# Kernel tuning notes

Measured on AMD Instinct MI355X. Metric: run time of the kernel, lower is better.

## Reference

```python
"""Hybrid diffusion / flow-matching backbone: 4 interleaved layers over latent tokens with an un-noised context prefix.

Layer i uses token mixer (i mod 2): 0 -> chunked gMLP spatial gating unit, 1 -> bidirectional S5 diagonal SSM.
Every token mixer is followed by a dense SwiGLU FFN. Every sub-layer is pre-normalised with RMSNorm and modulated
adaLN-style (shift, scale, gate) from SiLU(c) for latent tokens and from SiLU(c_ctx) for context tokens, using the
same per-layer linear map. Context tokens pass through the same layer weights and read only context tokens; latent
S5 scans start from the final context scan state of their own direction.

Inputs:  x (BATCH, SEQ, D_MODEL), c (BATCH, D_MODEL), ctx (BATCH, CTX_LEN, D_MODEL), c_ctx (D_MODEL,), weights.
Output:  latent stream (BATCH, SEQ, D_MODEL) after the final RMSNorm.
"""
import math
import jax
import jax.numpy as jnp
from jax import lax

D_MODEL = 2048
BATCH = 2
SEQ = 8192
DEPTH = 4

GRID_W = 64
CTX_LEN = 256
N_MIXERS = 2
CHUNK = 128
GM_WIDTH = 2 * D_MODEL
GM_HEADS = 16
GM_HEAD_DIM = GM_WIDTH // GM_HEADS
S5_WIDTH = D_MODEL
S5_GROUP = 16
S5_GROUPS = S5_WIDTH // S5_GROUP
S5_STATE = 64
FFN_HIDDEN = -(-8 * D_MODEL // (3 * 256)) * 256
N_GM_LAYERS = (DEPTH + 1) // 2
N_S5_LAYERS = DEPTH // 2
EPS = 1e-6


def rmsnorm(x, g):
    xf = x.astype(jnp.float32)
    y = xf * lax.rsqrt(jnp.mean(xf * xf, axis=-1, keepdims=True) + EPS)
    return (y * g.astype(jnp.float32)).astype(x.dtype)


def layernorm(x, g, b):
    xf = x.astype(jnp.float32)
    mu = jnp.mean(xf, axis=-1, keepdims=True)
    xc = xf - mu
    var = jnp.mean(xc * xc, axis=-1, keepdims=True)
    y = xc * lax.rsqrt(var + EPS) * g.astype(jnp.float32) + b.astype(jnp.float32)
    return y.astype(x.dtype)


def adaln(cond, w, b):
    m = jax.nn.silu(cond) @ w + b
    return jnp.split(m, 6, axis=-1)


def modulate(h, shift, scale):
    return h * (1 + scale) + shift


def sincos_2d(L):
    """Fixed 2D sin-cos absolute embedding of the latent grid, (L, D_MODEL)."""
    rows = L // GRID_W
    r, col = jnp.meshgrid(jnp.arange(rows, dtype=jnp.float32),
                          jnp.arange(GRID_W, dtype=jnp.float32), indexing='ij')
    r = r.reshape(-1)
    col = col.reshape(-1)
    q = D_MODEL // 4
    omega = 1.0 / (10000.0 ** (jnp.arange(q, dtype=jnp.float32) / q))

    def emb(p):
        ang = p[:, None] * omega[None, :]
        return jnp.concatenate([jnp.sin(ang), jnp.cos(ang)], axis=-1)

    return jnp.concatenate([emb(r), emb(col)], axis=-1)


def swiglu(h, w1, w3, w2):
    return (jax.nn.silu(h @ w1) * (h @ w3)) @ w2


def gmlp_mixer(h, w_in, ln_g, ln_b, w_s, b_s, w_out):
    """Chunked spatial gating unit: u * (W_s v + b), W_s per head group over CHUNK positions (bidirectional)."""
    bsz, L, _ = h.shape
    z = jax.nn.gelu(h @ w_in)
    u, v = jnp.split(z, 2, axis=-1)
    v = layernorm(v, ln_g, ln_b)
    n_chunks = L // CHUNK
    vc = v.reshape(bsz, n_chunks, CHUNK, GM_HEADS, GM_HEAD_DIM)
    s = jnp.einsum('hij,bcjhd->bcihd', w_s, vc) + b_s.T[None, None, :, :, None]
    return (u * s.reshape(bsz, L, GM_WIDTH)) @ w_out


def s5_discretize(a_re, a_im, log_dt, b_re, b_im):
    """Zero-order hold: A_bar = exp(dt A), B_bar = (A_bar - 1) / A * B. Per-group step size."""
    A = lax.complex(a_re.astype(jnp.float32), a_im.astype(jnp.float32))
    dt = jnp.exp(log_dt.astype(jnp.float32))[:, None]
    dtA = A * dt
    a_bar = jnp.exp(dtA)
    Bm = lax.complex(b_re.astype(jnp.float32), b_im.astype(jnp.float32))
    b_bar = ((a_bar - 1) / A)[..., None] * Bm
    return (dtA, a_bar, b_bar)


def _linrec_combine(e1, e2):
    a1, b1 = e1
    a2, b2 = e2
    return a1 * a2, a2 * b1 + b2


def s5_scan(u, h0, dtA, a_bar, b_bar, c_re, c_im, emit):
    """One-direction S5 scan. u (B, L, G, Q) float32, h0 (B, G, P) complex64.
    Associative scan over positions within CHUNK-sized blocks, state carried between blocks.
    Returns (Re(C h) of shape (B, L, G, Q) or None, final state (B, G, P))."""
    bsz, L = u.shape[0], u.shape[1]
    n_chunks = L // CHUNK
    uc = jnp.moveaxis(u.reshape(bsz, n_chunks, CHUNK, S5_GROUPS, S5_GROUP), 1, 0)
    decay = jnp.exp(jnp.arange(1, CHUNK + 1, dtype=jnp.float32)[:, None, None] * dtA)
    br, bi = jnp.real(b_bar), jnp.imag(b_bar)
    cr, ci = c_re.astype(jnp.float32), c_im.astype(jnp.float32)

    def body(h, uk):
        bu = lax.complex(jnp.einsum('gpq,btgq->btgp', br, uk),
                         jnp.einsum('gpq,btgq->btgp', bi, uk))
        a = jnp.broadcast_to(a_bar, bu.shape)
        _, hs = lax.associative_scan(_linrec_combine, (a, bu), axis=1)
        hs = hs + decay * h[:, None]
        y = (jnp.einsum('gqp,btgp->btgq', cr, jnp.real(hs))
             - jnp.einsum('gqp,btgp->btgq', ci, jnp.imag(hs))) if emit else None
        return hs[:, -1], y

    h_final, ys = lax.scan(body, h0, uc)
    y = jnp.moveaxis(ys, 0, 1).reshape(bsz, L, S5_GROUPS, S5_GROUP) if emit else None
    return y, h_final


def s5_readout(y_fwd, y_bwd, u, d, w_glu, dtype):
    """Sum of directions + D*u, then GELU and full GLU output projection."""
    y = y_fwd + y_bwd + u * d.astype(jnp.float32).reshape(S5_GROUPS, S5_GROUP)
    z = jax.nn.gelu(y.reshape(y.shape[0], y.shape[1], S5_WIDTH)).astype(dtype)
    a, g = jnp.split(z @ w_glu, 2, axis=-1)
    return a * jax.nn.sigmoid(g)


def s5_mixer(hl, hc, w_in, a_re, a_im, log_dt, b_re, b_im, c_re, c_im, d, w_glu, ctx_out):
    """Bidirectional S5 over context (alone) and latent (initialised from context final states).
    hl (B, L, D), hc (B, CTX_LEN, D). Per-direction params indexed [0]=forward, [1]=backward."""
    dirs = [s5_discretize(a_re[k], a_im[k], log_dt[k], b_re[k], b_im[k]) + (c_re[k], c_im[k])
            for k in range(2)]

    def proj(h):
        return (h @ w_in).astype(jnp.float32).reshape(h.shape[0], h.shape[1], S5_GROUPS, S5_GROUP)

    uc = proj(hc)
    ul = proj(hl)
    h0 = jnp.zeros((hc.shape[0], S5_GROUPS, S5_STATE), jnp.complex64)
    y_cf, h_cf = s5_scan(uc, h0, *dirs[0], ctx_out)
    y_cb, h_cb = s5_scan(uc[:, ::-1], h0, *dirs[1], ctx_out)
    y_lf, _ = s5_scan(ul, h_cf, *dirs[0], True)
    y_lb, _ = s5_scan(ul[:, ::-1], h_cb, *dirs[1], True)
    out_l = s5_readout(y_lf, y_lb[:, ::-1], ul, d, w_glu, hl.dtype)
    out_c = s5_readout(y_cf, y_cb[:, ::-1], uc, d, w_glu, hc.dtype) if ctx_out else None
    return out_l, out_c


def setup_inputs(seed: int = 0) -> dict:
    key = jax.random.key(seed)
    ks = jax.random.split(key, 32)
    f32 = jnp.float32
    D, F, EA, EB = D_MODEL, FFN_HIDDEN, GM_WIDTH, S5_WIDTH
    G, P, Q = S5_GROUPS, S5_STATE, S5_GROUP
    nrm = lambda k, shape, s: jax.random.normal(k, shape, f32) * s
    a_im = jnp.broadcast_to(math.pi * jnp.arange(P, dtype=f32), (N_S5_LAYERS, 2, G, P))
    return {
        "x": nrm(ks[0], (BATCH, SEQ, D), 1.0),
        "c": nrm(ks[1], (BATCH, D), 1.0),
        "ctx": nrm(ks[2], (BATCH, CTX_LEN, D), 1.0),
        "c_ctx": nrm(ks[3], (D,), 1.0),
        "ada_w": nrm(ks[4], (DEPTH, D, 6 * D), 0.5 * D ** -0.5),
        "ada_b": nrm(ks[5], (DEPTH, 6 * D), 0.01),
        "norm1_g": 1.0 + nrm(ks[6], (DEPTH, D), 0.02),
        "norm2_g": 1.0 + nrm(ks[7], (DEPTH, D), 0.02),
        "ffn_w1": nrm(ks[8], (DEPTH, D, F), D ** -0.5),
        "ffn_w3": nrm(ks[9], (DEPTH, D, F), D ** -0.5),
        "ffn_w2": nrm(ks[10], (DEPTH, F, D), F ** -0.5),
        "gm_w_in": nrm(ks[11], (N_GM_LAYERS, D, 2 * EA), D ** -0.5),
        "gm_ln_g": 1.0 + nrm(ks[12], (N_GM_LAYERS, EA), 0.02),
        "gm_ln_b": nrm(ks[13], (N_GM_LAYERS, EA), 0.02),
        "gm_w_s": nrm(ks[14], (N_GM_LAYERS, GM_HEADS, CHUNK, CHUNK), CHUNK ** -0.5),
        "gm_b_s": 1.0 + nrm(ks[15], (N_GM_LAYERS, GM_HEADS, CHUNK), 0.1),
        "gm_w_out": nrm(ks[16], (N_GM_LAYERS, EA, D), EA ** -0.5),
        "s5_w_in": nrm(ks[17], (N_S5_LAYERS, D, EB), D ** -0.5),
        "s5_a_re": -0.5 * jnp.exp(nrm(ks[18], (N_S5_LAYERS, 2, G, P), 0.05)),
        "s5_a_im": a_im,
        "s5_log_dt": jax.random.uniform(ks[19], (N_S5_LAYERS, 2, G), f32,
                                        math.log(1e-3), math.log(1e-1)),
        "s5_b_re": nrm(ks[20], (N_S5_LAYERS, 2, G, P, Q), (2 * Q) ** -0.5),
        "s5_b_im": nrm(ks[21], (N_S5_LAYERS, 2, G, P, Q), (2 * Q) ** -0.5),
        "s5_c_re": nrm(ks[22], (N_S5_LAYERS, 2, G, Q, P), P ** -0.5),
        "s5_c_im": nrm(ks[23], (N_S5_LAYERS, 2, G, Q, P), P ** -0.5),
        "s5_d": nrm(ks[24], (N_S5_LAYERS, EB), 1.0),
        "s5_w_glu": nrm(ks[25], (N_S5_LAYERS, EB, 2 * D), EB ** -0.5),
        "final_g": 1.0 + nrm(ks[26], (D,), 0.02),
    }


def reference(x, c, ctx, c_ctx, ada_w, ada_b, norm1_g, norm2_g, ffn_w1, ffn_w3, ffn_w2,
              gm_w_in, gm_ln_g, gm_ln_b, gm_w_s, gm_b_s, gm_w_out,
              s5_w_in, s5_a_re, s5_a_im, s5_log_dt, s5_b_re, s5_b_im, s5_c_re, s5_c_im, s5_d, s5_w_glu,
              final_g):
    L = x.shape[1]
    h = x + sincos_2d(L).astype(x.dtype)[None]
    hc = ctx
    s5_layers = [i for i in range(DEPTH) if i % N_MIXERS == 1]
    last_s5 = s5_layers[-1] if s5_layers else -1
    cond_l = c[:, None, :]
    cond_c = c_ctx[None, None, :]
    for i in range(DEPTH):
        ctx_read = i <= last_s5
        ctx_carry = i < last_s5
        j = i // N_MIXERS
        sh1, sc1, g1, sh2, sc2, g2 = adaln(cond_l, ada_w[i], ada_b[i])
        hin = modulate(rmsnorm(h, norm1_g[i]), sh1, sc1)
        if ctx_read:
            csh1, csc1, cg1, csh2, csc2, cg2 = adaln(cond_c, ada_w[i], ada_b[i])
            cin = modulate(rmsnorm(hc, norm1_g[i]), csh1, csc1)
        if i % N_MIXERS == 0:
            gm = (gm_w_in[j], gm_ln_g[j], gm_ln_b[j], gm_w_s[j], gm_b_s[j], gm_w_out[j])
            h = h + g1 * gmlp_mixer(hin, *gm)
            if ctx_carry:
                hc = hc + cg1 * gmlp_mixer(cin, *gm)
        else:
            out_l, out_c = s5_mixer(hin, cin, s5_w_in[j], s5_a_re[j], s5_a_im[j], s5_log_dt[j],
                                    s5_b_re[j], s5_b_im[j], s5_c_re[j], s5_c_im[j], s5_d[j],
                                    s5_w_glu[j], ctx_carry)
            h = h + g1 * out_l
            if ctx_carry:
                hc = hc + cg1 * out_c
        h = h + g2 * swiglu(modulate(rmsnorm(h, norm2_g[i]), sh2, sc2), ffn_w1[i], ffn_w3[i], ffn_w2[i])
        if ctx_carry:
            hc = hc + cg2 * swiglu(modulate(rmsnorm(hc, norm2_g[i]), csh2, csc2),
                                   ffn_w1[i], ffn_w3[i], ffn_w2[i])
    return rmsnorm(h, final_g)
```

## Files before the change

kernel.hip:

```cpp
#include <hip/hip_runtime.h>
#include <cstdio>
#include <cstdint>
namespace pg8 {
#define PG8_LAS __attribute__((address_space(3)))
typedef unsigned short bf16_t;
typedef short bf16x8 __attribute__((ext_vector_type(8)));
typedef float f32x4 __attribute__((ext_vector_type(4)));
typedef unsigned u32x4 __attribute__((ext_vector_type(4)));
constexpr int BM = 256, BK = 64, HALF = 128, HTB = HALF * BK * 2  , STAGE_BYTES = 8 * HTB, NXCD = 8, WGM = 8;

__host__ __device__ __forceinline__ int lds_byte(int r, int c) { const int st = (r >> 4) * 2 + (c >> 5), rr = r & 15, cc = c & 31, ob = rr * 64 + cc * 2; return st * 1024 + (ob ^ (((ob >> 9) & 1) << 5)); }
__host__ __device__ __forceinline__ void stage_rc(int b, int& R, int& C) { const int st = b / 1024, sb = b % 1024, swz = sb ^ (((sb >> 9) & 1) << 5); R = (st >> 1) * 16 + swz / 64; C = (st & 1) * 32 + (swz % 64) / 2; }
__host__ __device__ __forceinline__ int perm32(int rho) { const int n = rho >> 4, i = rho & 15; return 8 * (i >> 2) + 4 * n + (i & 3); }

struct Unit { int pm, pn; int koff; };
struct Gemm { const bf16_t* A; const bf16_t* Bt; int M, N, K; int lda, ldb; };

struct StaticOrder {
    int nM, nN, nwg, G, c;
    __host__ __device__ void init(int M, int N, int G_, int c_) { nM = M / BM; nN = N / BM; nwg = nM * nN; G = G_; c = c_; }
    __host__ __device__ bool next(int i, Unit& u) const {
        const long L = (long)i * G + c; if (L >= nwg) return false;
        int wgid = (int)L; { const int q = nwg / NXCD, r = nwg % NXCD, xcd = wgid % NXCD, off = wgid / NXCD; wgid = (xcd < r ? xcd * (q + 1) : r * (q + 1) + (xcd - r) * q) + off; }
        const int nig = WGM * nN, gid = wgid / nig, fm = gid * WGM, gsz = (nM - fm) < WGM ? (nM - fm) : WGM;
// ... 45 lines not shown
        bf16_t* base = isv ? V : U;
#pragma unroll
        for (int ai = 0; ai < 2; ++ai)
#pragma unroll
            for (int m = 0; m < 4; ++m) { const int row = row0 + ai * HALF + m * 16; bf16_t* rowp = base + (size_t)row * 4096 + col0; float s = 0.f, ss = 0.f;
#pragma unroll
                for (int bj = 0; bj < 2; ++bj) { f32x4 v0 = acc[ai][bj][m][0], v1 = acc[ai][bj][m][1];
#pragma unroll
                    for (int e = 0; e < 4; ++e) { v0[e] = gelu_tanh_f(v0[e]); v1[e] = gelu_tanh_f(v1[e]); s += v0[e] + v1[e]; ss += v0[e] * v0[e] + v1[e] * v1[e]; }
                    u32x4 w; w.x = cvt_pk_bf16(v0[0], v0[1]); w.y = cvt_pk_bf16(v0[2], v0[3]); w.z = cvt_pk_bf16(v1[0], v1[1]); w.w = cvt_pk_bf16(v1[2], v1[3]);
                    *(u32x4*)(rowp + bj * HALF) = w; }
                if (isv) { s += __shfl_xor(s, 16); s += __shfl_xor(s, 32); ss += __shfl_xor(ss, 16); ss += __shfl_xor(ss, 32);
                    if (fq == 0) { f32x2 o; o.x = s; o.y = ss; *(f32x2*)(vstat + ((size_t)row * 64 + (u.pn - 16) * 4 + wc) * 2) = o; } } }
    }
};
struct EpiResid {
    static constexpr bool PERM = false, AFTER_DRAIN = false;
    float* H; const float* gate; int dry;
    __device__ __forceinline__ void operator()(const f32x4 (&acc)[2][2][4][2], const Unit& u, int wr, int wc, int fr, int fq) const {
        if (dry) return;
        const int row0 = u.pm * BM + wr * 64 + fr, col0 = u.pn * BM + wc * 32 + 4 * fq;
        const float* g = gate + row_set(u.pm) * (6 * 2048) + col0;
        f32x4 gv[2][2];
#pragma unroll
        for (int bj = 0; bj < 2; ++bj)
#pragma unroll
            for (int n = 0; n < 2; ++n) gv[bj][n] = *(const f32x4*)(g + bj * HALF + n * 16);
#pragma unroll
        for (int ai = 0; ai < 2; ++ai)
#pragma unroll
            for (int m = 0; m < 4; ++m) { float* rowp = H + (size_t)(row0 + ai * HALF + m * 16) * 2048 + col0;
#pragma unroll
                for (int bj = 0; bj < 2; ++bj)
#pragma unroll
                    for (int n = 0; n < 2; ++n) { f32x4* p = (f32x4*)(rowp + bj * HALF + n * 16); *p = *p + gv[bj][n] * acc[ai][bj][m][n]; } }
    }
};
struct EpiSwiGLU {
    static constexpr bool PERM = true, AFTER_DRAIN = false;
    bf16_t* O;
    __device__ __forceinline__ void operator()(const f32x4 (&acc)[2][2][4][2], const Unit& u, int wr, int wc, int fr, int fq) const {
        const int row0 = u.pm * BM + wr * 64 + fr, col0 = u.pn * HALF + wc * 32 + 8 * fq;
#pragma unroll
        for (int ai = 0; ai < 2; ++ai)
#pragma unroll
            for (int m = 0; m < 4; ++m) { bf16_t* rowp = O + (size_t)(row0 + ai * HALF + m * 16) * 5632 + col0;
                f32x4 a0 = acc[ai][0][m][0], a1 = acc[ai][0][m][1]; const f32x4 b0 = acc[ai][1][m][0], b1 = acc[ai][1][m][1];
#pragma unroll
                for (int e = 0; e < 4; ++e) { a0[e] = silu_f(a0[e]) * b0[e]; a1[e] = silu_f(a1[e]) * b1[e]; }
                u32x4 w; w.x = cvt_pk_bf16(a0[0], a0[1]); w.y = cvt_pk_bf16(a0[2], a0[3]); w.z = cvt_pk_bf16(a1[0], a1[1]); w.w = cvt_pk_bf16(a1[2], a1[3]);
                *(u32x4*)rowp = w; }
    }
};
struct EpiGluResid {
    static constexpr bool PERM = false, AFTER_DRAIN = false;
    float* H; const float* gate; int dry;
    __device__ __forceinline__ void operator()(const f32x4 (&acc)[2][2][4][2], const Unit& u, int wr, int wc, int fr, int fq) const {
        if (dry) return;
        const int row0 = u.pm * BM + wr * 64 + fr, col0 = u.pn * HALF + wc * 32 + 4 * fq;
        const float* g = gate + row_set(u.pm) * (6 * 2048) + col0;
        f32x4 gv[2];
#pragma unroll
        for (int n = 0; n < 2; ++n) gv[n] = *(const f32x4*)(g + n * 16);
#pragma unroll
        for (int ai = 0; ai < 2; ++ai)
#pragma unroll
            for (int m = 0; m < 4; ++m) { float* rowp = H + (size_t)(row0 + ai * HALF + m * 16) * 2048 + col0;
#pragma unroll
                for (int n = 0; n < 2; ++n) { const f32x4 a = acc[ai][0][m][n], gg = acc[ai][1][m][n]; f32x4 o;
#pragma unroll
                    for (int e = 0; e < 4; ++e) o[e] = a[e] * sigmoid_f(gg[e]);
                    f32x4* p = (f32x4*)(rowp + n * 16); *p = *p + gv[n] * o; } }
    }
};

struct GroupOrder {
    int G, c;
    __host__ __device__ void init(int G_, int c_) { G = G_; c = c_; }
    __host__ __device__ bool next(int i, Unit& u) const { const int L = i * G + c; if (L >= 512) return false; u.pm = L; u.pn = L >> 2; u.koff = 0; return true; }
    __device__ __forceinline__ void a_ready(const Unit&) const {}
    __device__ __forceinline__ void done(const Unit&) const {}
};
struct EpiS5In {
    static constexpr bool PERM = true, AFTER_DRAIN = false;
    bf16_t* XL; bf16_t* XC;
    __device__ __forceinline__ void operator()(const f32x4 (&acc)[2][2][4][2], const Unit& u, int wr, int wc, int fr, int fq) const {
        const int row0 = u.pm * BM + wr * 64 + fr;
// ... 394 lines not shown
    bf16* WSB = (bf16*)(a.ws + WS_WSB);
    for (int i = gtid; i < 2 * 16 * 128 * 128; i += ngt) WSB[i] = (bf16)f2bf(a.in[I_GWS][i]);
    f32x2* S5A = (f32x2*)(a.ws + WS_S5A); f32x2* S5B = (f32x2*)(a.ws + WS_S5B);
    for (int i = gtid; i < 2 * 2 * SG * SP; i += ngt) {
        const int lg = i / SP;
        const float dt = expf(a.in[I_SLDT][lg]), are = a.in[I_SARE][i], aim = a.in[I_SAIM][i];
        const float e = expf(dt * are), th = dt * aim, abr = e * cosf(th), abi = e * sinf(th);
        f32x2 ab; ab.x = abr; ab.y = abi; S5A[i] = ab;
        const float nr = abr - 1.0f, ni = abi, den = 1.0f / (are * are + aim * aim);
        const float cr = (nr * are + ni * aim) * den, ci = (ni * are - nr * aim) * den;
        for (int q = 0; q < SQ; ++q) { const float br = a.in[I_SBRE][(size_t)i * SQ + q], bi = a.in[I_SBIM][(size_t)i * SQ + q];
            f32x2 o; o.x = cr * br - ci * bi; o.y = cr * bi + ci * br; S5B[(size_t)i * SQ + q] = o; }
    }
}

template <bool INIT> __device__ __forceinline__ void norm_phase(const Args& a, const float* gain, const float* modl  , int which, int vcu, int G, int nslab = 0, const float* sgate = nullptr, int mrows = M) {
    PHASE_IDS; const int gw = vcu * NWAVES + wave, ngw = G * NWAVES;
    float* H = (float*)(a.ws + WS_H); bf16* XN = (bf16*)(a.ws + WS_XN);
    for (int row = gw; row < mrows; row += ngw) {
        const int set = row < ML ? (row >> 13) : 2;
        GAS f32x4* hr = (GAS f32x4*)(H + (size_t)row * D) + lane;
        f32x4 v[8];
        if (INIT) {
            if (row < ML) {
                const GAS f32x4* xr = (const GAS f32x4*)(a.in[I_X] + (size_t)row * D) + lane;
#pragma unroll
                for (int j = 0; j < 8; ++j) v[j] = xr[64 * j];
                const int t = row & (SEQ - 1); const float pr = (float)(t >> 6), pc = (float)(t & 63);
#pragma unroll
                for (int jj = 0; jj < 2; ++jj)
#pragma unroll
                    for (int e = 0; e < 4; ++e) { const float om = exp2f(-(float)(256 * jj + 4 * lane + e) * (13.287712379549449f / 512.0f));
                        const float ar = pr * om, ac = pc * om;
                        v[0 + jj][e] += sinf(ar); v[2 + jj][e] += cosf(ar); v[4 + jj][e] += sinf(ac); v[6 + jj][e] += cosf(ac); }
            } else {
                const GAS f32x4* xr = (const GAS f32x4*)(a.in[I_CTX] + (size_t)(row - ML) * D) + lane;
#pragma unroll
                for (int j = 0; j < 8; ++j) v[j] = xr[64 * j];
            }
#pragma unroll
            for (int j = 0; j < 8; ++j) hr[64 * j] = v[j];
        } else {
#pragma unroll
            for (int j = 0; j < 8; ++j) v[j] = hr[64 * j];
            if (nslab > 0 && row >= ML) {
                const GAS f32x4* sp = (const GAS f32x4*)((const float*)(a.ws + WS_SLAB) + (size_t)(row - ML) * D) + lane; const GAS f32x4* gp2 = (const GAS f32x4*)sgate + lane;
                f32x4 t[8];
#pragma unroll
                for (int j = 0; j < 8; ++j) t[j] = sp[64 * j];
                for (int s = 1; s < nslab; ++s) {
#pragma unroll
                    for (int j = 0; j < 8; ++j) t[j] += sp[(size_t)s * (512 * D / 4) + 64 * j]; }
#pragma unroll
                for (int j = 0; j < 8; ++j) { v[j] += gp2[64 * j] * t[j]; hr[64 * j] = v[j]; }
            }
        }
        float ss = 0.f;
#pragma unroll
        for (int j = 0; j < 8; ++j) ss += (v[j].x * v[j].x + v[j].y * v[j].y) + (v[j].z * v[j].z + v[j].w * v[j].w);
        const float rinv = 1.0f / sqrtf(wave_sum(ss) * (1.0f / D) + EPS);
        const GAS f32x4* gp = (const GAS f32x4*)gain + lane;
        const GAS f32x4* shp = (const GAS f32x4*)(modl + (size_t)set * 12288 + (which * 3 + 0) * D) + lane;
        const GAS f32x4* scp = (const GAS f32x4*)(modl + (size_t)set * 12288 + (which * 3 + 1) * D) + lane;
        GAS v2u* o8 = (GAS v2u*)(XN + (size_t)row * D) + lane;
#pragma unroll
        for (int j = 0; j < 8; ++j) { const f32x4 g = gp[64 * j], sh = shp[64 * j], sc = scp[64 * j];
            const f32x4 y = v[j] * rinv * g * (1.0f + sc) + sh;
            v2u o; o.x = pk2(y.x, y.y); o.y = pk2(y.z, y.w); o8[64 * j] = o; }
    }
}
__device__ __forceinline__ void final_phase(const Args& a, int vcu, int G) {
    PHASE_IDS; const int gw = vcu * NWAVES + wave, ngw = G * NWAVES;
    const float* H = (const float*)(a.ws + WS_H);
    for (int row = gw; row < ML; row += ngw) {
        const GAS f32x4* hr = (const GAS f32x4*)(H + (size_t)row * D) + lane;
        f32x4 v[8]; float ss = 0.f;
#pragma unroll
        for (int j = 0; j < 8; ++j) { v[j] = hr[64 * j]; ss += (v[j].x * v[j].x + v[j].y * v[j].y) + (v[j].z * v[j].z + v[j].w * v[j].w); }
        const float rinv = 1.0f / sqrtf(wave_sum(ss) * (1.0f / D) + EPS);
        const GAS f32x4* gp = (const GAS f32x4*)a.in[I_FING] + lane;
        GAS f32x4* o = (GAS f32x4*)(a.out + (size_t)row * D) + lane;
#pragma unroll
        for (int j = 0; j < 8; ++j) o[64 * j] = v[j] * rinv * gp[64 * j];
    }
}

__device__ __forceinline__ void sgu_phase(const Args& a, int gl  , LAS unsigned char* lds, int wg, int nwg, int dry) {
    PHASE_IDS;
    bf16* ZU = (bf16*)(a.ws + WS_ZU); const bf16* ZV = (const bf16*)(a.ws + WS_ZV); const float* VSTAT = (const float*)(a.ws + WS_VSTAT);
    const bf16* WSB = (const bf16*)(a.ws + WS_WSB) + (size_t)gl * 16 * 128 * 128;
    const float* bs = a.in[I_GBS] + gl * 16 * 128; const float* lng = a.in[I_GLNG] + gl * EA; const float* lnb = a.in[I_GLNB] + gl * EA;
    LAS f32x2* st = (LAS f32x2*)lds;
    const int n = lane & 31, h = lane >> 5;
    for (int unit = wg; unit < NCHUNK * NH; unit += nwg) {
        const int c = unit / NH, hd = unit % NH, r0 = c * CHUNK;
        { const int j = tid >> 2, part = tid & 3; const GAS f32x4* p = (const GAS f32x4*)(VSTAT + ((size_t)(r0 + j) * 64 + part * 16) * 2);
          float s = 0.f, ss = 0.f;
#pragma unroll
// ... 177 lines not shown
            const float sr = __builtin_bit_cast(float, arr[j] << 16), si = __builtin_bit_cast(float, arr[j] & 0xffff0000u); \
            const float nr = a16.x * hr - a16.y * hi + sr, ni = a16.x * hi + a16.y * hr + si; hr = nr; hi = ni; } } while (0)
        S5_LOAD(0, b0); S5_LOAD(1, b1); S5_LOAD(2, b2);
#pragma unroll 1
        for (int it = 0; it < 11; ++it) { const int bi = 3 * it;
            S5_PROC(bi, b0);     if (bi + 3 < 33) S5_LOAD(bi + 3, b0);
            S5_PROC(bi + 1, b1); if (bi + 4 < 33) S5_LOAD(bi + 4, b1);
            S5_PROC(bi + 2, b2); if (bi + 5 < 33) S5_LOAD(bi + 5, b2);
        }
#undef S5_CIDX
#undef S5_LOAD
#undef S5_PROC
    }
}

#ifndef MK_ONE_LAUNCH
#define MK_ONE_LAUNCH 1
#endif
constexpr int N_PHASES = 2 + 2 * 16;

__global__ void __launch_bounds__(NTHR, 2) fwd_kernel(Args args) {
    extern __shared__ __attribute__((aligned(16))) unsigned char lds_raw[];
    LAS unsigned char* lds = (LAS unsigned char*)lds_raw;
    const int tid = threadIdx.x;
    const int G = gridDim.x, bx = blockIdx.x;
    const int vcu = (G % 8 == 0) ? (bx % 8) * (G / 8) + bx / 8 : bx;
    unsigned char* ws = args.ws;
    volatile LAS unsigned* MISC = (volatile LAS unsigned*)(lds + MISC_OFF);
    for (int u = tid; u < (LDS_BYTES - LDSCTL_OFF) / 4; u += NTHR) ((LAS unsigned*)(lds + LDSCTL_OFF))[u] = 0u;
    __syncthreads();
    const int lo = args.ph_lo, hi = args.ph_hi;
    XcdBarrier bar; bar.bar = (unsigned*)(ws + WS_CTL) + CW_BAR; bar.x = 0; bar.st = nullptr;
    if (hi - lo > 1) bar = xcd_barrier_post((unsigned*)(ws + WS_CTL) + CW_BAR, MISC + 8);
#define RUN(k) (lo <= (k) && (k) < hi)
#ifndef PROBE_MASK
#define PROBE_MASK 0
#endif
#define REP(kind) for (int rep = 0, nrep = 1 + ((PROBE_MASK >> (kind)) & 1); rep < nrep; ++rep)
#ifndef PROBE_WET
#define PROBE_WET 0
#endif
#define GATE(p) ((PROBE_WET && rep) ? (const float*)(ws + WS_CTL + 512 * 1024) : (p))
#define DRY (PROBE_WET ? 0 : rep)
#define REPSYNC() do { if (rep + 1 < nrep) __syncthreads(); } while (0)
#define SEAM(k) do { if (RUN(k) && RUN((k) + 1)) { xcd_barrier(bar); if ((PROBE_MASK >> 12) & 1) xcd_barrier(bar); } } while (0)
    float* H = (float*)(ws + WS_H); pg8::bf16_t* XN = (pg8::bf16_t*)(ws + WS_XN);
    const float* MOD = (const float*)(ws + WS_MOD);

#ifndef NO_PRO
    if (RUN(0)) REP(0) {
        adaln_items(args, lds, vcu, G);
        transpose_items(args, lds, vcu, G);
        small_prologue(args, vcu, G);
#if !S5_NAIVE
        __syncthreads();
        s5_precompute(args, lds, vcu, G);
#endif
        REPSYNC();
    }
#endif
    SEAM(0);
    if (RUN(1)) REP(1) norm_phase<true>(args, args.in[I_N1G], MOD, 0, vcu, G);
    SEAM(1);

#ifdef UNROLL_LP
#pragma unroll
#else
#pragma unroll 1
#endif
    for (int lp = 0; lp < 2; ++lp) {
        const int pb = 2 + lp * 16;
        {
            const int layer = 2 * lp; const float* modl = MOD + (size_t)layer * 3 * 12288;
            if (RUN(pb + 0)) { REP(2) {
                pg8::Gemm g{XN, (const pg8::bf16_t*)(ws + WS_WGIN) + (size_t)lp * 8192 * 2048, M, 8192, D}; pg8::StaticOrder S; S.init(M, 8192, G, bx);
                pg8::EpiG1 E{(pg8::bf16_t*)(ws + WS_ZU), (pg8::bf16_t*)(ws + WS_ZV), (float*)(ws + WS_VSTAT)};
                pg8::gemm_phase<pg8::EpiG1, pg8::StaticOrder, true, true>(lds + RING_OFF, g, S, E);
                REPSYNC(); }
            }
            SEAM(pb + 0);
            #ifndef NO_SGU
            if (RUN(pb + 1)) REP(3) sgu_phase(args, lp, lds, bx, G, rep);
#endif
            SEAM(pb + 1);
            if (RUN(pb + 2)) { REP(4) {
                pg8::Gemm g{(const pg8::bf16_t*)(ws + WS_ZU), (const pg8::bf16_t*)(ws + WS_WGOUT) + (size_t)lp * 2048 * 4096, ML, D, EA}; pg8::StaticOrder S; S.init(ML, D, G, bx);
                pg8::EpiResid E{H, GATE(modl + 2 * D), DRY};
                pg8::gemm_phase<pg8::EpiResid, pg8::StaticOrder, true, true>(lds + RING_OFF, g, S, E);
                __syncthreads();
                pg8::Gemm gc{(const pg8::bf16_t*)(ws + WS_ZU), (const pg8::bf16_t*)(ws + WS_WGOUT) + (size_t)lp * 2048 * 4096, M, D, 512, EA, EA}; pg8::SliceOrder SS; SS.init(G, bx, 8, 512);
                pg8::EpiSlab ES{(float*)(ws + WS_SLAB), 1024};
                pg8::gemm_phase<pg8::EpiSlab, pg8::SliceOrder, true, true>(lds + RING_OFF, gc, SS, ES);
                REPSYNC(); }
            }
            SEAM(pb + 2);
            if (RUN(pb + 3)) REP(1) norm_phase<false>(args, args.in[I_N2G] + layer * D, modl, 1, vcu, G, rep ? 0 : 8, modl + 2 * 12288 + 2 * D);
            SEAM(pb + 3);
            if (RUN(pb + 4)) { REP(5) {
                pg8::Gemm g{XN, (const pg8::bf16_t*)(ws + WS_WF13) + (size_t)layer * 11264 * 2048, M, 2 * FF, D}; pg8::StaticOrder S; S.init(M, 2 * FF, G, bx);
                pg8::EpiSwiGLU E{(pg8::bf16_t*)(ws + WS_HID)};
                pg8::gemm_phase<pg8::EpiSwiGLU, pg8::StaticOrder, true, true>(lds + RING_OFF, g, S, E);
                REPSYNC(); }
            }
            SEAM(pb + 4);
            if (RUN(pb + 5)) { REP(6) {
                pg8::Gemm g{(const pg8::bf16_t*)(ws + WS_HID), (const pg8::bf16_t*)(ws + WS_WF2) + (size_t)layer * 2048 * 5632, ML, D, FF}; pg8::StaticOrder S; S.init(ML, D, G, bx);
                pg8::EpiResid E{H, GATE(modl + 5 * D), DRY};
                pg8::gemm_phase<pg8::EpiResid, pg8::StaticOrder, true, true>(lds + RING_OFF, g, S, E);
                if (true) { __syncthreads();
                pg8::Gemm gc{(const pg8::bf16_t*)(ws + WS_HID), (const pg8::bf16_t*)(ws + WS_WF2) + (size_t)layer * 2048 * 5632, M, D, 512, FF, FF}; pg8::SliceOrder SS; SS.init(G, bx, 11, 512);
                pg8::EpiSlab ES{(float*)(ws + WS_SLAB), 1024};
                pg8::gemm_phase<pg8::EpiSlab, pg8::SliceOrder, true, true>(lds + RING_OFF, gc, SS, ES); }
                REPSYNC(); }
            }
            SEAM(pb + 5);
            if (RUN(pb + 6)) REP(1) norm_phase<false>(args, args.in[I_N1G] + (layer + 1) * D, modl + 3 * 12288, 0, vcu, G, rep ? 0 : 11, modl + 2 * 12288 + 5 * D);
            SEAM(pb + 6);
        }
        {
            const int layer = 2 * lp + 1; const float* modl = MOD + (size_t)layer * 3 * 12288; const int ps = pb + 7;
            const int Mrows = lp == 0 ? M : ML;
#if S5_NAIVE
            if (RUN(ps + 0)) {
                pg8::Gemm g{XN, (const pg8::bf16_t*)(ws + WS_WSIN) + (size_t)lp * 2048 * 2048, M, D, D}; pg8::StaticOrder S; S.init(M, D, G, bx);
                pg8::EpiPlainBf16 E{(pg8::bf16_t*)(ws + WS_SU), D};
                pg8::gemm_phase<pg8::EpiPlainBf16, pg8::StaticOrder, true, true>(lds + RING_OFF, g, S, E);
            }
            SEAM(ps + 0);
            if (RUN(ps + 1)) s5_naive_phase(args, lp, bx, G);
            SEAM(ps + 1);
            if (RUN(ps + 2)) s5_combine_phase(args, lp, vcu, G);
            SEAM(ps + 2);
            SEAM(ps + 3);
#else
            if (RUN(ps + 0)) { REP(7) {
                pg8::Gemm g{XN, (const pg8::bf16_t*)(ws + WS_WSIN) + (size_t)lp * 2048 * 2048, M, D, D}; pg8::StaticOrder S; S.init(M, D, G, bx);
                pg8::EpiS5In E{(pg8::bf16_t*)(ws + WS_XL), (pg8::bf16_t*)(ws + WS_XC)};
                pg8::gemm_phase<pg8::EpiS5In, pg8::StaticOrder, true, true>(lds + RING_OFF, g, S, E);
                REPSYNC(); }
            }
            SEAM(ps + 0);
            if (RUN(ps + 1)) { REP(8) {
                pg8::Gemm g{(const pg8::bf16_t*)(ws + WS_XL), (const pg8::bf16_t*)(ws + WS_M2T) + (size_t)lp * SG * 256 * 256, SG * 1024, 256, 256, 512}; pg8::GroupOrder S; S.init(G, vcu);
                pg8::EpiS5State E{(pg8::bf16_t*)(ws + WS_SL)};
                pg8::gemm_phase<pg8::EpiS5State, pg8::GroupOrder, true, true>(lds + RING_OFF, g, S, E);
                s5_ctx_gemm<false>(args, lp, vcu, G);
                REPSYNC(); }
            }
            SEAM(ps + 1);
            if (RUN(ps + 2)) REP(9) s5_carry_phase(args, lp, bx, G);
            SEAM(ps + 2);
            if (RUN(ps + 3)) { REP(10) {
                pg8::Gemm g{(const pg8::bf16_t*)(ws + WS_XL), (const pg8::bf16_t*)(ws + WS_MOUTT) + (size_t)lp * SG * 256 * 512, SG * 1024, 256, 512, 512}; pg8::GroupOrder S; S.init(G, vcu);
                pg8::EpiS5Out E{(pg8::bf16_t*)(ws + WS_Z)};
                pg8::gemm_phase<pg8::EpiS5Out, pg8::GroupOrder, true, true>(lds + RING_OFF, g, S, E);
                s5_ctx_gemm<true>(args, lp, vcu, G);
                REPSYNC(); }
            }
            SEAM(ps + 3);
#endif
            if (RUN(ps + 4)) { REP(11) {
                pg8::Gemm g{(const pg8::bf16_t*)(ws + WS_Z), (const pg8::bf16_t*)(ws + WS_WGLU) + (size_t)lp * 4096 * 2048, Mrows, 2 * D, D}; pg8::StaticOrder S; S.init(Mrows, 2 * D, G, bx);
                pg8::EpiGluResid E{H, GATE(modl + 2 * D), DRY};
                pg8::gemm_phase<pg8::EpiGluResid, pg8::StaticOrder, true, true>(lds + RING_OFF, g, S, E);
                REPSYNC(); }
            }
            SEAM(ps + 4);
            if (RUN(ps + 5)) REP(1) norm_phase<false>(args, args.in[I_N2G] + layer * D, modl, 1, vcu, G, 0, nullptr, Mrows);
            SEAM(ps + 5);
            if (RUN(ps + 6)) { REP(5) {
                pg8::Gemm g{XN, (const pg8::bf16_t*)(ws + WS_WF13) + (size_t)layer * 11264 * 2048, Mrows, 2 * FF, D}; pg8::StaticOrder S; S.init(Mrows, 2 * FF, G, bx);
                pg8::EpiSwiGLU E{(pg8::bf16_t*)(ws + WS_HID)};
                pg8::gemm_phase<pg8::EpiSwiGLU, pg8::StaticOrder, true, true>(lds + RING_OFF, g, S, E);
                REPSYNC(); }
            }
            SEAM(ps + 6);
            if (RUN(ps + 7)) { REP(6) {
                pg8::Gemm g{(const pg8::bf16_t*)(ws + WS_HID), (const pg8::bf16_t*)(ws + WS_WF2) + (size_t)layer * 2048 * 5632, ML, D, FF}; pg8::StaticOrder S; S.init(ML, D, G, bx);
                pg8::EpiResid E{H, GATE(modl + 5 * D), DRY};
                pg8::gemm_phase<pg8::EpiResid, pg8::StaticOrder, true, true>(lds + RING_OFF, g, S, E);
                if (lp == 0) { __syncthreads();
                pg8::Gemm gc{(const pg8::bf16_t*)(ws + WS_HID), (const pg8::bf16_t*)(ws + WS_WF2) + (size_t)layer * 2048 * 5632, M, D, 512, FF, FF}; pg8::SliceOrder SS; SS.init(G, bx, 11, 512);
                pg8::EpiSlab ES{(float*)(ws + WS_SLAB), 1024};
                pg8::gemm_phase<pg8::EpiSlab, pg8::SliceOrder, true, true>(lds + RING_OFF, gc, SS, ES); }
                REPSYNC(); }
            }
            SEAM(ps + 7);
            if (RUN(ps + 8)) {
                REP(1) if (lp == 0) norm_phase<false>(args, args.in[I_N1G] + (layer + 1) * D, modl + 3 * 12288, 0, vcu, G, rep ? 0 : 11, modl + 2 * 12288 + 5 * D);
                else final_phase(args, vcu, G);
            }
            SEAM(ps + 8);
        }
    }
#undef RUN
#undef SEAM
}

extern "C" void kernel_launch(void* const* d_in, const int* in_sizes, int n_in, void* d_out, int out_size, void* d_ws, size_t ws_size, hipStream_t stream) {
// ... 27 lines not shown
```

Before: 8.255 ms.

## Store residual stream in fp16 instead of fp32 to halve its traffic

The residual stream H moves from fp32 to fp16 storage. The residual GEMM epilogues now read-modify-write 8-wide fp16 vectors using the permuted accumulator layout, and the norm, init and final phases read and write the fp16 stream. This halves the bytes of every residual read and write, trading away residual accumulation precision and risking larger numerical error across layers. The diff also adds disabled probe-flush and GEMM template macros that default to the old behaviour.

Measured after the change: 7.925 ms. -4.0%, faster.

```diff
diff --git a/kernel.hip b/kernel.hip
--- a/kernel.hip
+++ b/kernel.hip
@@ -83,26 +83,28 @@
                     if (fq == 0) { f32x2 o; o.x = s; o.y = ss; *(f32x2*)(vstat + ((size_t)row * 64 + (u.pn - 16) * 4 + wc) * 2) = o; } } }
     }
 };
+typedef _Float16 h16x8 __attribute__((ext_vector_type(8)));
 struct EpiResid {
-    static constexpr bool PERM = false, AFTER_DRAIN = false;
-    float* H; const float* gate; int dry;
+    static constexpr bool PERM = true, AFTER_DRAIN = false;
+    _Float16* H; const float* gate; int dry;
     __device__ __forceinline__ void operator()(const f32x4 (&acc)[2][2][4][2], const Unit& u, int wr, int wc, int fr, int fq) const {
         if (dry) return;
-        const int row0 = u.pm * BM + wr * 64 + fr, col0 = u.pn * BM + wc * 32 + 4 * fq;
+        const int row0 = u.pm * BM + wr * 64 + fr, col0 = u.pn * BM + wc * 32 + 8 * fq;
         const float* g = gate + row_set(u.pm) * (6 * 2048) + col0;
         f32x4 gv[2][2];
 #pragma unroll
         for (int bj = 0; bj < 2; ++bj)
 #pragma unroll
-            for (int n = 0; n < 2; ++n) gv[bj][n] = *(const f32x4*)(g + bj * HALF + n * 16);
+            for (int n = 0; n < 2; ++n) gv[bj][n] = *(const f32x4*)(g + bj * HALF + n * 4);
 #pragma unroll
         for (int ai = 0; ai < 2; ++ai)
 #pragma unroll
-            for (int m = 0; m < 4; ++m) { float* rowp = H + (size_t)(row0 + ai * HALF + m * 16) * 2048 + col0;
-#pragma unroll
-                for (int bj = 0; bj < 2; ++bj)
-#pragma unroll
-                    for (int n = 0; n < 2; ++n) { f32x4* p = (f32x4*)(rowp + bj * HALF + n * 16); *p = *p + gv[bj][n] * acc[ai][bj][m][n]; } }
+            for (int m = 0; m < 4; ++m) { _Float16* rowp = H + (size_t)(row0 + ai * HALF + m * 16) * 2048 + col0;
+#pragma unroll
+                for (int bj = 0; bj < 2; ++bj) { h16x8* p = (h16x8*)(rowp + bj * HALF); h16x8 hv = *p;
+#pragma unroll
+                    for (int e = 0; e < 4; ++e) { hv[e] = (_Float16)((float)hv[e] + gv[bj][0][e] * acc[ai][bj][m][0][e]); hv[4 + e] = (_Float16)((float)hv[4 + e] + gv[bj][1][e] * acc[ai][bj][m][1][e]); }
+                    *p = hv; } }
     }
 };
 struct EpiSwiGLU {
@@ -122,24 +124,24 @@
     }
 };
 struct EpiGluResid {
-    static constexpr bool PERM = false, AFTER_DRAIN = false;
-    float* H; const float* gate; int dry;
+    static constexpr bool PERM = true, AFTER_DRAIN = false;
+    _Float16* H; const float* gate; int dry;
     __device__ __forceinline__ void operator()(const f32x4 (&acc)[2][2][4][2], const Unit& u, int wr, int wc, int fr, int fq) const {
         if (dry) return;
-        const int row0 = u.pm * BM + wr * 64 + fr, col0 = u.pn * HALF + wc * 32 + 4 * fq;
+        const int row0 = u.pm * BM + wr * 64 + fr, col0 = u.pn * HALF + wc * 32 + 8 * fq;
         const float* g = gate + row_set(u.pm) * (6 * 2048) + col0;
         f32x4 gv[2];
 #pragma unroll
-        for (int n = 0; n < 2; ++n) gv[n] = *(const f32x4*)(g + n * 16);
+        for (int n = 0; n < 2; ++n) gv[n] = *(const f32x4*)(g + n * 4);
 #pragma unroll
         for (int ai = 0; ai < 2; ++ai)
 #pragma unroll
-            for (int m = 0; m < 4; ++m) { float* rowp = H + (size_t)(row0 + ai * HALF + m * 16) * 2048 + col0;
-#pragma unroll
-                for (int n = 0; n < 2; ++n) { const f32x4 a = acc[ai][0][m][n], gg = acc[ai][1][m][n]; f32x4 o;
-#pragma unroll
-                    for (int e = 0; e < 4; ++e) o[e] = a[e] * sigmoid_f(gg[e]);
-                    f32x4* p = (f32x4*)(rowp + n * 16); *p = *p + gv[n] * o; } }
+            for (int m = 0; m < 4; ++m) { h16x8* p = (h16x8*)(H + (size_t)(row0 + ai * HALF + m * 16) * 2048 + col0); h16x8 hv = *p;
+#pragma unroll
+                for (int n = 0; n < 2; ++n) { const f32x4 a = acc[ai][0][m][n], gg = acc[ai][1][m][n];
+#pragma unroll
+                    for (int e = 0; e < 4; ++e) hv[4 * n + e] = (_Float16)((float)hv[4 * n + e] + gv[n][e] * a[e] * sigmoid_f(gg[e])); }
+                *p = hv; }
     }
 };
 
@@ -564,74 +566,92 @@
     }
 }
 
+typedef _Float16 h16x8 __attribute__((ext_vector_type(8)));
 template <bool INIT> __device__ __forceinline__ void norm_phase(const Args& a, const float* gain, const float* modl  , int which, int vcu, int G, int nslab = 0, const float* sgate = nullptr, int mrows = M) {
     PHASE_IDS; const int gw = vcu * NWAVES + wave, ngw = G * NWAVES;
-    float* H = (float*)(a.ws + WS_H); bf16* XN = (bf16*)(a.ws + WS_XN);
+    _Float16* H = (_Float16*)(a.ws + WS_H); bf16* XN = (bf16*)(a.ws + WS_XN);
     for (int row = gw; row < mrows; row += ngw) {
         const int set = row < ML ? (row >> 13) : 2;
-        GAS f32x4* hr = (GAS f32x4*)(H + (size_t)row * D) + lane;
-        f32x4 v[8];
+        GAS h16x8* hr = (GAS h16x8*)(H + (size_t)row * D) + lane;
+        float v[4][8];
         if (INIT) {
+            const float* src = row < ML ? a.in[I_X] + (size_t)row * D : a.in[I_CTX] + (size_t)(row - ML) * D;
+            const GAS f32x4* xr = (const GAS f32x4*)src + 2 * lane;
+#pragma unroll
+            for (int j = 0; j < 4; ++j) { const f32x4 x0 = xr[128 * j], x1 = xr[128 * j + 1];
+#pragma unroll
+                for (int e = 0; e < 4; ++e) { v[j][e] = x0[e]; v[j][4 + e] = x1[e]; } }
             if (row < ML) {
-                const GAS f32x4* xr = (const GAS f32x4*)(a.in[I_X] + (size_t)row * D) + lane;
-#pragma unroll
-                for (int j = 0; j < 8; ++j) v[j] = xr[64 * j];
                 const int t = row & (SEQ - 1); const float pr = (float)(t >> 6), pc = (float)(t & 63);
 #pragma unroll
-                for (int jj = 0; jj < 2; ++jj)
-#pragma unroll
-                    for (int e = 0; e < 4; ++e) { const float om = exp2f(-(float)(256 * jj + 4 * lane + e) * (13.287712379549449f / 512.0f));
-                        const float ar = pr * om, ac = pc * om;
-                        v[0 + jj][e] += sinf(ar); v[2 + jj][e] += cosf(ar); v[4 + jj][e] += sinf(ac); v[6 + jj][e] += cosf(ac); }
-            } else {
-                const GAS f32x4* xr = (const GAS f32x4*)(a.in[I_CTX] + (size_t)(row - ML) * D) + lane;
-#pragma unroll
-                for (int j = 0; j < 8; ++j) v[j] = xr[64 * j];
-            }
-#pragma unroll
-            for (int j = 0; j < 8; ++j) hr[64 * j] = v[j];
+                for (int e = 0; e < 8; ++e) { const float om = exp2f(-(float)(8 * lane + e) * (13.287712379549449f / 512.0f)); const float ar = pr * om, ac = pc * om;
+                    v[0][e] += sinf(ar); v[1][e] += cosf(ar); v[2][e] += sinf(ac); v[3][e] += cosf(ac); }
+            }
         } else {
 #pragma unroll
-            for (int j = 0; j < 8; ++j) v[j] = hr[64 * j];
+            for (int j = 0; j < 4; ++j) { const h16x8 hv = hr[64 * j];
+#pragma unroll
+                for (int e = 0; e < 8; ++e) v[j][e] = (float)hv[e]; }
             if (nslab > 0 && row >= ML) {
-                const GAS f32x4* sp = (const GAS f32x4*)((const float*)(a.ws + WS_SLAB) + (size_t)(row - ML) * D) + lane; const GAS f32x4* gp2 = (const GAS f32x4*)sgate + lane;
-                f32x4 t[8];
-#pragma unroll
-                for (int j = 0; j < 8; ++j) t[j] = sp[64 * j];
+                const GAS f32x4* sp = (const GAS f32x4*)((const float*)(a.ws + WS_SLAB) + (size_t)(row - ML) * D) + 2 * lane; const GAS f32x4* gp2 = (const GAS f32x4*)sgate + 2 * lane;
+                f32x4 t[4][2];
+#pragma unroll
+                for (int j = 0; j < 4; ++j) { t[j][0] = sp[128 * j]; t[j][1] = sp[128 * j + 1]; }
                 for (int s = 1; s < nslab; ++s) {
 #pragma unroll
-                    for (int j = 0; j < 8; ++j) t[j] += sp[(size_t)s * (512 * D / 4) + 64 * j]; }
-#pragma unroll
-                for (int j = 0; j < 8; ++j) { v[j] += gp2[64 * j] * t[j]; hr[64 * j] = v[j]; }
-            }
+                    for (int j = 0; j < 4; ++j) { t[j][0] += sp[(size_t)s * (512 * D / 4) + 128 * j]; t[j][1] += sp[(size_t)s * (512 * D / 4) + 128 * j + 1]; } }
+#pragma unroll
+                for (int j = 0; j < 4; ++j) { const f32x4 g0 = gp2[128 * j], g1 = gp2[128 * j + 1];
+#pragma unroll
+                    for (int e = 0; e < 4; ++e) { v[j][e] += g0[e] * t[j][0][e]; v[j][4 + e] += g1[e] * t[j][1][e]; } }
+            }
+        }
+        if (INIT || (nslab > 0 && row >= ML)) {
+#pragma unroll
+            for (int j = 0; j < 4; ++j) { h16x8 hv;
+#pragma unroll
+                for (int e = 0; e < 8; ++e) { hv[e] = (_Float16)v[j][e]; v[j][e] = (float)hv[e]; }
+                hr[64 * j] = hv; }
         }
         float ss = 0.f;
 #pragma unroll
-        for (int j = 0; j < 8; ++j) ss += (v[j].x * v[j].x + v[j].y * v[j].y) + (v[j].z * v[j].z + v[j].w * v[j].w);
+        for (int j = 0; j < 4; ++j)
+#pragma unroll
+            for (int e = 0; e < 8; ++e) ss += v[j][e] * v[j][e];
         const float rinv = 1.0f / sqrtf(wave_sum(ss) * (1.0f / D) + EPS);
-        const GAS f32x4* gp = (const GAS f32x4*)gain + lane;
-        const GAS f32x4* shp = (const GAS f32x4*)(modl + (size_t)set * 12288 + (which * 3 + 0) * D) + lane;
-        const GAS f32x4* scp = (const GAS f32x4*)(modl + (size_t)set * 12288 + (which * 3 + 1) * D) + lane;
-        GAS v2u* o8 = (GAS v2u*)(XN + (size_t)row * D) + lane;
-#pragma unroll
-        for (int j = 0; j < 8; ++j) { const f32x4 g = gp[64 * j], sh = shp[64 * j], sc = scp[64 * j];
-            const f32x4 y = v[j] * rinv * g * (1.0f + sc) + sh;
-            v2u o; o.x = pk2(y.x, y.y); o.y = pk2(y.z, y.w); o8[64 * j] = o; }
+        const GAS f32x4* gp = (const GAS f32x4*)gain + 2 * lane;
+        const GAS f32x4* shp = (const GAS f32x4*)(modl + (size_t)set * 12288 + (which * 3 + 0) * D) + 2 * lane;
+        const GAS f32x4* scp = (const GAS f32x4*)(modl + (size_t)set * 12288 + (which * 3 + 1) * D) + 2 * lane;
+        GAS v4u* o16 = (GAS v4u*)(XN + (size_t)row * D) + lane;
+#pragma unroll
+        for (int j = 0; j < 4; ++j) { float y[8];
+#pragma unroll
+            for (int hlf = 0; hlf < 2; ++hlf) { const f32x4 g = gp[128 * j + hlf], sh = shp[128 * j + hlf], sc = scp[128 * j + hlf];
+#pragma unroll
+                for (int e = 0; e < 4; ++e) y[4 * hlf + e] = v[j][4 * hlf + e] * rinv * g[e] * (1.0f + sc[e]) + sh[e]; }
+            v4u o; o.x = pk2(y[0], y[1]); o.y = pk2(y[2], y[3]); o.z = pk2(y[4], y[5]); o.w = pk2(y[6], y[7]); o16[64 * j] = o; }
     }
 }
 __device__ __forceinline__ void final_phase(const Args& a, int vcu, int G) {
     PHASE_IDS; const int gw = vcu * NWAVES + wave, ngw = G * NWAVES;
-    const float* H = (const float*)(a.ws + WS_H);
+    const _Float16* H = (const _Float16*)(a.ws + WS_H);
     for (int row = gw; row < ML; row += ngw) {
-        const GAS f32x4* hr = (const GAS f32x4*)(H + (size_t)row * D) + lane;
-        f32x4 v[8]; float ss = 0.f;
-#pragma unroll
-        for (int j = 0; j < 8; ++j) { v[j] = hr[64 * j]; ss += (v[j].x * v[j].x + v[j].y * v[j].y) + (v[j].z * v[j].z + v[j].w * v[j].w); }
+        const GAS h16x8* hr = (const GAS h16x8*)(H + (size_t)row * D) + lane;
+        float v[4][8]; float ss = 0.f;
+#pragma unroll
+        for (int j = 0; j < 4; ++j) { const h16x8 hv = hr[64 * j];
+#pragma unroll
+            for (int e = 0; e < 8; ++e) { v[j][e] = (float)hv[e]; ss += v[j][e] * v[j][e]; } }
         const float rinv = 1.0f / sqrtf(wave_sum(ss) * (1.0f / D) + EPS);
-        const GAS f32x4* gp = (const GAS f32x4*)a.in[I_FING] + lane;
-        GAS f32x4* o = (GAS f32x4*)(a.out + (size_t)row * D) + lane;
-#pragma unroll
-        for (int j = 0; j < 8; ++j) o[64 * j] = v[j] * rinv * gp[64 * j];
+        const GAS f32x4* gp = (const GAS f32x4*)a.in[I_FING] + 2 * lane;
+        GAS f32x4* o = (GAS f32x4*)(a.out + (size_t)row * D) + 2 * lane;
+#pragma unroll
+        for (int j = 0; j < 4; ++j)
+#pragma unroll
+            for (int hlf = 0; hlf < 2; ++hlf) { const f32x4 g = gp[128 * j + hlf]; f32x4 r;
+#pragma unroll
+                for (int e = 0; e < 4; ++e) r[e] = v[j][4 * hlf + e] * rinv * g[e];
+                o[128 * j + hlf] = r; }
     }
 }
 
@@ -839,6 +859,23 @@
     }
 }
 
+__device__ __forceinline__ void probe_flush(const Args& a, int vcu, int G) {
+    PHASE_IDS; const int gt = vcu * NTHR + tid, ngt = G * NTHR;
+    const GAS f32x4* p1 = (const GAS f32x4*)a.in[I_W1]; const GAS f32x4* p3 = (const GAS f32x4*)a.in[I_W3];
+    f32x4 s = {0.f, 0.f, 0.f, 0.f};
+    const int n4 = 4 * 2048 * 5632 / 4;
+#pragma unroll 8
+    for (int i = gt; i < n4; i += ngt) { s += p1[i]; s += p3[i]; }
+    if (s.x + s.y + s.z + s.w == 1.2345e30f) ((float*)(a.ws + WS_CTL))[1000 + (tid & 7)] = s.x;
+    __syncthreads();
+}
+
+#ifndef GEMM_ALIGN
+#define GEMM_ALIGN true
+#endif
+#ifndef GEMM_SP2
+#define GEMM_SP2 true
+#endif
 #ifndef MK_ONE_LAUNCH
 #define MK_ONE_LAUNCH 1
 #endif
@@ -867,9 +904,12 @@
 #endif
 #define GATE(p) ((PROBE_WET && rep) ? (const float*)(ws + WS_CTL + 512 * 1024) : (p))
 #define DRY (PROBE_WET ? 0 : rep)
-#define REPSYNC() do { if (rep + 1 < nrep) __syncthreads(); } while (0)
+#ifndef PROBE_FLUSH
+#define PROBE_FLUSH 0
+#endif
+#define REPSYNC() do { if (rep + 1 < nrep) { __syncthreads(); if (PROBE_FLUSH == 1) probe_flush(args, vcu, G); } else if (PROBE_FLUSH == 2) { __syncthreads(); probe_flush(args, vcu, G); } } while (0)
 #define SEAM(k) do { if (RUN(k) && RUN((k) + 1)) { xcd_barrier(bar); if ((PROBE_MASK >> 12) & 1) xcd_barrier(bar); } } while (0)
-    float* H = (float*)(ws + WS_H); pg8::bf16_t* XN = (pg8::bf16_t*)(ws + WS_XN);
+    _Float16* H = (_Float16*)(ws + WS_H); pg8::bf16_t* XN = (pg8::bf16_t*)(ws + WS_XN);
     const float* MOD = (const float*)(ws + WS_MOD);
 
 #ifndef NO_PRO
@@ -900,7 +940,7 @@
             if (RUN(pb + 0)) { REP(2) {
                 pg8::Gemm g{XN, (const pg8::bf16_t*)(ws + WS_WGIN) + (size_t)lp * 8192 * 2048, M, 8192, D}; pg8::StaticOrder S; S.init(M, 8192, G, bx);
                 pg8::EpiG1 E{(pg8::bf16_t*)(ws + WS_ZU), (pg8::bf16_t*)(ws + WS_ZV), (float*)(ws + WS_VSTAT)};
-                pg8::gemm_phase<pg8::EpiG1, pg8::StaticOrder, true, true>(lds + RING_OFF, g, S, E);
+                pg8::gemm_phase<pg8::EpiG1, pg8::StaticOrder, GEMM_ALIGN, GEMM_SP2>(lds + RING_OFF, g, S, E);
                 REPSYNC(); }
             }
             SEAM(pb + 0);
@@ -911,11 +951,11 @@
             if (RUN(pb + 2)) { REP(4) {
                 pg8::Gemm g{(const pg8::bf16_t*)(ws + WS_ZU), (const pg8::bf16_t*)(ws + WS_WGOUT) + (size_t)lp * 2048 * 4096, ML, D, EA}; pg8::StaticOrder S; S.init(ML, D, G, bx);
                 pg8::EpiResid E{H, GATE(modl + 2 * D), DRY};
-                pg8::gemm_phase<pg8::EpiResid, pg8::StaticOrder, true, true>(lds + RING_OFF, g, S, E);
+                pg8::gemm_phase<pg8::EpiResid, pg8::StaticOrder, GEMM_ALIGN, GEMM_SP2>(lds + RING_OFF, g, S, E);
                 __syncthreads();
                 pg8::Gemm gc{(const pg8::bf16_t*)(ws + WS_ZU), (const pg8::bf16_t*)(ws + WS_WGOUT) + (size_t)lp * 2048 * 4096, M, D, 512, EA, EA}; pg8::SliceOrder SS; SS.init(G, bx, 8, 512);
                 pg8::EpiSlab ES{(float*)(ws + WS_SLAB), 1024};
-                pg8::gemm_phase<pg8::EpiSlab, pg8::SliceOrder, true, true>(lds + RING_OFF, gc, SS, ES);
+                pg8::gemm_phase<pg8::EpiSlab, pg8::SliceOrder, GEMM_ALIGN, GEMM_SP2>(lds + RING_OFF, gc, SS, ES);
                 REPSYNC(); }
             }
             SEAM(pb + 2);
@@ -924,18 +964,18 @@
             if (RUN(pb + 4)) { REP(5) {
                 pg8::Gemm g{XN, (const pg8::bf16_t*)(ws + WS_WF13) + (size_t)layer * 11264 * 2048, M, 2 * FF, D}; pg8::StaticOrder S; S.init(M, 2 * FF, G, bx);
                 pg8::EpiSwiGLU E{(pg8::bf16_t*)(ws + WS_HID)};
-                pg8::gemm_phase<pg8::EpiSwiGLU, pg8::StaticOrder, true, true>(lds + RING_OFF, g, S, E);
+                pg8::gemm_phase<pg8::EpiSwiGLU, pg8::StaticOrder, GEMM_ALIGN, GEMM_SP2>(lds + RING_OFF, g, S, E);
                 REPSYNC(); }
             }
             SEAM(pb + 4);
             if (RUN(pb + 5)) { REP(6) {
                 pg8::Gemm g{(const pg8::bf16_t*)(ws + WS_HID), (const pg8::bf16_t*)(ws + WS_WF2) + (size_t)layer * 2048 * 5632, ML, D, FF}; pg8::StaticOrder S; S.init(ML, D, G, bx);
                 pg8::EpiResid E{H, GATE(modl + 5 * D), DRY};
-                pg8::gemm_phase<pg8::EpiResid, pg8::StaticOrder, true, true>(lds + RING_OFF, g, S, E);
+                pg8::gemm_phase<pg8::EpiResid, pg8::StaticOrder, GEMM_ALIGN, GEMM_SP2>(lds + RING_OFF, g, S, E);
                 if (true) { __syncthreads();
                 pg8::Gemm gc{(const pg8::bf16_t*)(ws + WS_HID), (const pg8::bf16_t*)(ws + WS_WF2) + (size_t)layer * 2048 * 5632, M, D, 512, FF, FF}; pg8::SliceOrder SS; SS.init(G, bx, 11, 512);
                 pg8::EpiSlab ES{(float*)(ws + WS_SLAB), 1024};
-                pg8::gemm_phase<pg8::EpiSlab, pg8::SliceOrder, true, true>(lds + RING_OFF, gc, SS, ES); }
+                pg8::gemm_phase<pg8::EpiSlab, pg8::SliceOrder, GEMM_ALIGN, GEMM_SP2>(lds + RING_OFF, gc, SS, ES); }
                 REPSYNC(); }
             }
             SEAM(pb + 5);
@@ -949,7 +989,7 @@
             if (RUN(ps + 0)) {
                 pg8::Gemm g{XN, (const pg8::bf16_t*)(ws + WS_WSIN) + (size_t)lp * 2048 * 2048, M, D, D}; pg8::StaticOrder S; S.init(M, D, G, bx);
                 pg8::EpiPlainBf16 E{(pg8::bf16_t*)(ws + WS_SU), D};
-                pg8::gemm_phase<pg8::EpiPlainBf16, pg8::StaticOrder, true, true>(lds + RING_OFF, g, S, E);
+                pg8::gemm_phase<pg8::EpiPlainBf16, pg8::StaticOrder, GEMM_ALIGN, GEMM_SP2>(lds + RING_OFF, g, S, E);
             }
             SEAM(ps + 0);
             if (RUN(ps + 1)) s5_naive_phase(args, lp, bx, G);
@@ -961,14 +1001,14 @@
             if (RUN(ps + 0)) { REP(7) {
                 pg8::Gemm g{XN, (const pg8::bf16_t*)(ws + WS_WSIN) + (size_t)lp * 2048 * 2048, M, D, D}; pg8::StaticOrder S; S.init(M, D, G, bx);
                 pg8::EpiS5In E{(pg8::bf16_t*)(ws + WS_XL), (pg8::bf16_t*)(ws + WS_XC)};
-                pg8::gemm_phase<pg8::EpiS5In, pg8::StaticOrder, true, true>(lds + RING_OFF, g, S, E);
+                pg8::gemm_phase<pg8::EpiS5In, pg8::StaticOrder, GEMM_ALIGN, GEMM_SP2>(lds + RING_OFF, g, S, E);
                 REPSYNC(); }
             }
             SEAM(ps + 0);
             if (RUN(ps + 1)) { REP(8) {
                 pg8::Gemm g{(const pg8::bf16_t*)(ws + WS_XL), (const pg8::bf16_t*)(ws + WS_M2T) + (size_t)lp * SG * 256 * 256, SG * 1024, 256, 256, 512}; pg8::GroupOrder S; S.init(G, vcu);
                 pg8::EpiS5State E{(pg8::bf16_t*)(ws + WS_SL)};
-                pg8::gemm_phase<pg8::EpiS5State, pg8::GroupOrder, true, true>(lds + RING_OFF, g, S, E);
+                pg8::gemm_phase<pg8::EpiS5State, pg8::GroupOrder, GEMM_ALIGN, GEMM_SP2>(lds + RING_OFF, g, S, E);
                 s5_ctx_gemm<false>(args, lp, vcu, G);
                 REPSYNC(); }
             }
@@ -978,7 +1018,7 @@
             if (RUN(ps + 3)) { REP(10) {
                 pg8::Gemm g{(const pg8::bf16_t*)(ws + WS_XL), (const pg8::bf16_t*)(ws + WS_MOUTT) + (size_t)lp * SG * 256 * 512, SG * 1024, 256, 512, 512}; pg8::GroupOrder S; S.init(G, vcu);
                 pg8::EpiS5Out E{(pg8::bf16_t*)(ws + WS_Z)};
-                pg8::gemm_phase<pg8::EpiS5Out, pg8::GroupOrder, true, true>(lds + RING_OFF, g, S, E);
+                pg8::gemm_phase<pg8::EpiS5Out, pg8::GroupOrder, GEMM_ALIGN, GEMM_SP2>(lds + RING_OFF, g, S, E);
                 s5_ctx_gemm<true>(args, lp, vcu, G);
                 REPSYNC(); }
             }
@@ -987,7 +1027,7 @@
             if (RUN(ps + 4)) { REP(11) {
                 pg8::Gemm g{(const pg8::bf16_t*)(ws + WS_Z), (const pg8::bf16_t*)(ws + WS_WGLU) + (size_t)lp * 4096 * 2048, Mrows, 2 * D, D}; pg8::StaticOrder S; S.init(Mrows, 2 * D, G, bx);
                 pg8::EpiGluResid E{H, GATE(modl + 2 * D), DRY};
-                pg8::gemm_phase<pg8::EpiGluResid, pg8::StaticOrder, true, true>(lds + RING_OFF, g, S, E);
+                pg8::gemm_phase<pg8::EpiGluResid, pg8::StaticOrder, GEMM_ALIGN, GEMM_SP2>(lds + RING_OFF, g, S, E);
                 REPSYNC(); }
             }
             SEAM(ps + 4);
@@ -996,18 +1036,18 @@
             if (RUN(ps + 6)) { REP(5) {
                 pg8::Gemm g{XN, (const pg8::bf16_t*)(ws + WS_WF13) + (size_t)layer * 11264 * 2048, Mrows, 2 * FF, D}; pg8::StaticOrder S; S.init(Mrows, 2 * FF, G, bx);
                 pg8::EpiSwiGLU E{(pg8::bf16_t*)(ws + WS_HID)};
-                pg8::gemm_phase<pg8::EpiSwiGLU, pg8::StaticOrder, true, true>(lds + RING_OFF, g, S, E);
+                pg8::gemm_phase<pg8::EpiSwiGLU, pg8::StaticOrder, GEMM_ALIGN, GEMM_SP2>(lds + RING_OFF, g, S, E);
                 REPSYNC(); }
             }
             SEAM(ps + 6);
             if (RUN(ps + 7)) { REP(6) {
                 pg8::Gemm g{(const pg8::bf16_t*)(ws + WS_HID), (const pg8::bf16_t*)(ws + WS_WF2) + (size_t)layer * 2048 * 5632, ML, D, FF}; pg8::StaticOrder S; S.init(ML, D, G, bx);
                 pg8::EpiResid E{H, GATE(modl + 5 * D), DRY};
-                pg8::gemm_phase<pg8::EpiResid, pg8::StaticOrder, true, true>(lds + RING_OFF, g, S, E);
+                pg8::gemm_phase<pg8::EpiResid, pg8::StaticOrder, GEMM_ALIGN, GEMM_SP2>(lds + RING_OFF, g, S, E);
                 if (lp == 0) { __syncthreads();
                 pg8::Gemm gc{(const pg8::bf16_t*)(ws + WS_HID), (const pg8::bf16_t*)(ws + WS_WF2) + (size_t)layer * 2048 * 5632, M, D, 512, FF, FF}; pg8::SliceOrder SS; SS.init(G, bx, 11, 512);
                 pg8::EpiSlab ES{(float*)(ws + WS_SLAB), 1024};
-                pg8::gemm_phase<pg8::EpiSlab, pg8::SliceOrder, true, true>(lds + RING_OFF, gc, SS, ES); }
+                pg8::gemm_phase<pg8::EpiSlab, pg8::SliceOrder, GEMM_ALIGN, GEMM_SP2>(lds + RING_OFF, gc, SS, ES); }
                 REPSYNC(); }
             }
             SEAM(ps + 7);
```
